# Kernel optimization log

Measured on AMD Instinct MI355X. Metric: run time of the kernel, lower is better.

## Reference

```python
import jax, jax.numpy as jnp
from jax import lax

D_MODEL = 1024
BATCH = 8
SEQ = 4096
DEPTH = 4

GRID_W = 64
CTX_LEN = 256
N_MIXERS = 3
D_FF = 2816
N_MOD = 9
ALPHA = (2 * DEPTH) ** 0.25
BETA = (8 * DEPTH) ** -0.25
LN_EPS = 1e-5

ML_INNER = 2 * D_MODEL
ML_HEADS = 4
ML_HEAD_DIM = ML_INNER // ML_HEADS
ML_QKV_BLOCK = 4
ML_CHUNK = 64
ML_CONV = 3

AT_HEADS = 16
AT_KV_HEADS = 4
AT_HEAD_DIM = 64
AT_WINDOW = 128
AT_BLOCK = 128
AT_SIDE_BLOCKS = -(-AT_WINDOW // AT_BLOCK)
ROPE_BASE = 10000.0

SC_WIDTH = 3

N_A = (DEPTH + 2) // N_MIXERS
N_B = (DEPTH + 1) // N_MIXERS
N_C = DEPTH // N_MIXERS


def layer_norm(x, g, b):
    xf = x.astype(jnp.float32)
    mu = xf.mean(-1, keepdims=True)
    var = jnp.mean(jnp.square(xf - mu), -1, keepdims=True)
    return ((xf - mu) * lax.rsqrt(var + LN_EPS) * g.astype(jnp.float32) + b.astype(jnp.float32)).astype(x.dtype)


def modulate(s, m, slot):
    return s * (1 + m[..., 3 * slot + 1, :]) + m[..., 3 * slot, :]


def gate_of(m, slot):
    return m[..., 3 * slot + 2, :]


def residual_post_norm(s, y, gate, weight, g, b):
    return layer_norm(ALPHA * s + weight * gate * y, g, b)


def swiglu(u, w_in, w_out):
    g, v = jnp.split(u @ w_in, 2, axis=-1)
    return (jax.nn.silu(g) * v) @ w_out


def dwconv_centred(u, w):
    K, C = w.shape
    return lax.conv_general_dilated(u, w[:, None, :], window_strides=(1,), padding=[(K // 2, K // 2)],
                                    dimension_numbers=('NWC', 'WIO', 'NWC'), feature_group_count=C)


def blockdiag(u, w):
    nblk, bs, _ = w.shape
    return jnp.einsum('blnc,ncd->blnd', u.reshape(u.shape[:2] + (nblk, bs)), w).reshape(u.shape)


def axial_rope(n_tokens, head_dim):
    rows_n = n_tokens // GRID_W
    rows = jnp.repeat(jnp.arange(rows_n), GRID_W).astype(jnp.float32)
    cols = jnp.tile(jnp.arange(GRID_W), rows_n).astype(jnp.float32)
    axis_dim = head_dim // 2
    freqs = ROPE_BASE ** (-jnp.arange(0, axis_dim, 2, dtype=jnp.float32) / axis_dim)
    ang = jnp.concatenate([rows[:, None] * freqs, cols[:, None] * freqs], axis=-1)
    return jnp.cos(ang), jnp.sin(ang)


def apply_rope(x, cos, sin):
    xf = x.astype(jnp.float32).reshape(x.shape[:-1] + (-1, 2))
    x1, x2 = xf[..., 0], xf[..., 1]
    return jnp.stack([x1 * cos - x2 * sin, x1 * sin + x2 * cos], axis=-1).reshape(x.shape).astype(x.dtype)


def sink_attend(q, k, v, mask, sink):
    G, R = q.shape[2], q.shape[3]
    s = jnp.einsum('bqgrd,bkgd->bgrqk', q, k).astype(jnp.float32)
    if mask is not None:
        s = jnp.where(mask, s, -jnp.inf)
    sk = sink.astype(jnp.float32).reshape(1, G, R, 1, 1)
    mx = jnp.maximum(s.max(-1, keepdims=True), sk)
    p = jnp.exp(s - mx)
    den = p.sum(-1, keepdims=True) + jnp.exp(sk - mx)
    return jnp.einsum('bgrqk,bkgd->bqgrd', (p / den).astype(v.dtype), v)


def window_attention(ul, uc, w_qkv, sink, w_o, ctx_out):
    B, S, _ = ul.shape
    Lc = uc.shape[1]
    H, G, d = AT_HEADS, AT_KV_HEADS, AT_HEAD_DIM
    R = H // G
    P = AT_SIDE_BLOCKS * AT_BLOCK
    nb = S // AT_BLOCK
    KW = (2 * AT_SIDE_BLOCKS + 1) * AT_BLOCK

    def proj(u):
        L = u.shape[1]
        q, k, v = jnp.split(u @ w_qkv, [H * d, (H + G) * d], axis=-1)
        return q.reshape(B, L, G, R, d) * d ** -0.5, k.reshape(B, L, G, d), v.reshape(B, L, G, d)

    ql, kl, vl = proj(ul)
    qc, kc, vc = proj(uc)
    cos, sin = axial_rope(S, d)
    ql = apply_rope(ql, cos[:, None, None], sin[:, None, None])
    kl = apply_rope(kl, cos[:, None], sin[:, None])

    def band(a):
        ab = jnp.pad(a, ((0, 0), (P, P), (0, 0), (0, 0))).reshape(B, nb + 2 * AT_SIDE_BLOCKS, AT_BLOCK, G, d)
        win = jnp.concatenate([ab[:, o:o + nb] for o in range(2 * AT_SIDE_BLOCKS + 1)], axis=2)
        return jnp.moveaxis(win, 1, 0)

    qb = jnp.moveaxis(ql.reshape(B, nb, AT_BLOCK, G, R, d), 1, 0)
    q_pos = jnp.arange(nb)[:, None] * AT_BLOCK + jnp.arange(AT_BLOCK)
    k_pos = jnp.arange(nb)[:, None] * AT_BLOCK - P + jnp.arange(KW)
    valid = ((jnp.abs(q_pos[:, :, None] - k_pos[:, None, :]) <= AT_WINDOW)
             & (k_pos >= 0)[:, None, :] & (k_pos < S)[:, None, :])
    mask = jnp.concatenate([valid, jnp.ones((nb, AT_BLOCK, Lc), dtype=bool)], axis=-1)

    def attend_block(args):
        q, kw, vw, m = args
        return sink_attend(q, jnp.concatenate([kw, kc], axis=1), jnp.concatenate([vw, vc], axis=1), m, sink)

    ol = lax.map(attend_block, (qb, band(kl), band(vl), mask))
    yl = jnp.moveaxis(ol, 0, 1).reshape(B, S, H * d) @ w_o
    yc = sink_attend(qc, kc, vc, None, sink).reshape(B, Lc, H * d) @ w_o if ctx_out else None
    return yl, yc


def mlstm_chunked(q, k, v, ig, fg, state):
    B, H, L, dh = q.shape
    T = ML_CHUNK
    nc = L // T
    k = k * dh ** -0.5
    chunk = lambda a: jnp.moveaxis(a.reshape((B, H, nc, T) + a.shape[3:]), 2, 0)
    logf = jax.nn.log_sigmoid(fg)
    causal = jnp.tril(jnp.ones((T, T), dtype=bool))

    def step(carry, inp):
        C, n, m = carry
        qc, kc, vc, ic, lf = inp
        b = jnp.cumsum(lf, axis=-1)
        g = b[..., -1]
        d_intra = jnp.where(causal, b[..., :, None] - b[..., None, :] + ic[..., None, :], -jnp.inf)
        d_inter = b + m[..., None]
        m_t = jnp.maximum(d_inter, d_intra.max(-1))
        w_intra = jnp.einsum('bhtd,bhsd->bhts', qc, kc) * jnp.exp(d_intra - m_t[..., None])
        w_inter = jnp.exp(d_inter - m_t)
        num = jnp.einsum('bhts,bhse->bhte', w_intra, vc) + w_inter[..., None] * jnp.einsum('bhtd,bhde->bhte', qc, C)
        den = w_intra.sum(-1) + w_inter * jnp.einsum('bhtd,bhd->bht', qc, n)
        h = num / jnp.maximum(jnp.abs(den), jnp.exp(-m_t))[..., None]
        a = g[..., None] - b + ic
        m_new = jnp.maximum(g + m, a.max(-1))
        w_s = jnp.exp(a - m_new[..., None])
        decay = jnp.exp(g + m - m_new)
        C = decay[..., None, None] * C + jnp.einsum('bhsd,bhse->bhde', kc * w_s[..., None], vc)
        n = decay[..., None] * n + jnp.einsum('bhs,bhsd->bhd', w_s, kc)
        return (C, n, m_new), h

    state, hs = lax.scan(step, state, (chunk(q), chunk(k), chunk(v), chunk(ig), chunk(logf)))
    return state, jnp.moveaxis(hs, 0, 2).reshape(B, H, L, dh)


def mlstm_mixer(ul, uc, w_up, conv_w, conv_b, w_qkv, w_if, b_if, skip, norm_g, w_down, ctx_out):
    E, H, dh = ML_INNER, ML_HEADS, ML_HEAD_DIM
    B = ul.shape[0]

    def prep(u):
        L = u.shape[1]
        xm, z = jnp.split(u @ w_up, 2, axis=-1)
        xc = jax.nn.silu(dwconv_centred(xm, conv_w) + conv_b)
        q, k, v = blockdiag(xc, w_qkv[0]), blockdiag(xc, w_qkv[1]), blockdiag(xm, w_qkv[2])
        gates = (jnp.einsum('ble,xeg->xbgl', q, w_if[:, :E]) + jnp.einsum('ble,xeg->xbgl', k, w_if[:, E:2 * E])
                 + jnp.einsum('ble,xeg->xbgl', v, w_if[:, 2 * E:])).astype(jnp.float32) \
            + b_if.astype(jnp.float32)[:, None, :, None]
        heads = lambda a: a.reshape(B, L, H, dh).transpose(0, 2, 1, 3).astype(jnp.float32)
        return xc, z, heads(q), heads(k), heads(v), gates

    p_c, p_l = prep(uc), prep(ul)
    zero = (jnp.zeros((B, H, dh, dh), jnp.float32), jnp.zeros((B, H, dh), jnp.float32), jnp.zeros((B, H), jnp.float32))

    def scan_dir(p, direction, state):
        q, k, v, gates = p[2:]
        ig, fg = gates[direction, :, :H], gates[direction, :, H:]
        if direction == 1:
            q, k, v, ig, fg = [jnp.flip(a, axis=2) for a in (q, k, v, ig, fg)]
        state, h = mlstm_chunked(q, k, v, ig, fg, state)
        return state, (jnp.flip(h, axis=2) if direction == 1 else h)

    st_f, hc_f = scan_dir(p_c, 0, zero)
    st_b, hc_b = scan_dir(p_c, 1, zero)
    _, hl_f = scan_dir(p_l, 0, st_f)
    _, hl_b = scan_dir(p_l, 1, st_b)

    def finish(p, h):
        xc, z = p[0], p[1]
        L = xc.shape[1]
        h = jax.nn.sigmoid(z.astype(jnp.float32)).reshape(B, L, H, dh) * h.transpose(0, 2, 1, 3)
        mu = h.mean(-1, keepdims=True)
        var = jnp.mean(jnp.square(h - mu), -1, keepdims=True)
        h = ((h - mu) * lax.rsqrt(var + LN_EPS) * norm_g.astype(jnp.float32).reshape(H, dh)).reshape(B, L, E)
        return (h.astype(xc.dtype) + skip * xc) @ w_down

    return finish(p_l, hl_f + hl_b), (finish(p_c, hc_f + hc_b) if ctx_out else None)


def short_conv_mixer(u, w_in, conv_w, w_out):
    bg, cg, xt = jnp.split(u @ w_in, 3, axis=-1)
    return (bg * dwconv_centred(cg * xt, conv_w)) @ w_out


def setup_inputs(seed: int = 0) -> dict:
    key = jax.random.key(seed)
    ks = jax.random.split(key, 26)
    f32 = jnp.float32
    nrm = lambda k, shape, s: jax.random.normal(k, shape, f32) * s
    D, E, H, F = D_MODEL, ML_INNER, ML_HEADS, D_FF
    at_cols = (AT_HEADS + 2 * AT_KV_HEADS) * AT_HEAD_DIM
    ml_b_if = jnp.concatenate([nrm(ks[15], (N_A, 2, H), 0.1),
                               jnp.linspace(3.0, 6.0, H, dtype=f32) + nrm(ks[16], (N_A, 2, H), 0.1)], axis=-1)
    return {
        'x': nrm(ks[0], (BATCH, SEQ, D), 1.0),
        'c': nrm(ks[1], (BATCH, D), 1.0),
        'ctx': nrm(ks[2], (BATCH, CTX_LEN, D), 1.0),
        'c_ctx': nrm(ks[3], (D,), 1.0),
        'mod_w': nrm(ks[4], (DEPTH, D, N_MOD * D), 0.5 * D ** -0.5),
        'mod_b': nrm(ks[5], (DEPTH, N_MOD * D), 0.02),
        'ln_g': 1.0 + nrm(ks[6], (DEPTH, 3, D), 0.02),
        'ln_b': nrm(ks[7], (DEPTH, 3, D), 0.02),
        'ffn_w_in': nrm(ks[8], (DEPTH, 2, D, 2 * F), D ** -0.5),
        'ffn_w_out': nrm(ks[9], (DEPTH, 2, F, D), BETA * F ** -0.5),
        'ml_w_up': nrm(ks[10], (N_A, D, 2 * E), D ** -0.5),
        'ml_conv_w': nrm(ks[11], (N_A, ML_CONV, E), ML_CONV ** -0.5),
        'ml_conv_b': nrm(ks[12], (N_A, E), 0.02),
        'ml_w_qkv': nrm(ks[13], (N_A, 3, E // ML_QKV_BLOCK, ML_QKV_BLOCK, ML_QKV_BLOCK), ML_QKV_BLOCK ** -0.5),
        'ml_w_if': nrm(ks[14], (N_A, 2, 3 * E, 2 * H), 0.1 * (3 * E) ** -0.5),
        'ml_b_if': ml_b_if,
        'ml_skip': 1.0 + nrm(ks[17], (N_A, E), 0.02),
        'ml_norm_g': 1.0 + nrm(ks[18], (N_A, E), 0.02),
        'ml_w_down': nrm(ks[19], (N_A, E, D), BETA * E ** -0.5),
        'at_w_qkv': nrm(ks[20], (N_B, D, at_cols), D ** -0.5),
# ... rest of the reference not shown
```

## Files before the change

### kernel.hip

```cpp
#include <hip/hip_runtime.h>
#include <hip/hip_cooperative_groups.h>
#include <cstdio>
#include <cstdint>
namespace cg = cooperative_groups;

typedef unsigned short bf16_t;
typedef short bf16x8 __attribute__((ext_vector_type(8)));
typedef short bf16x4 __attribute__((ext_vector_type(4)));
typedef float f32x4 __attribute__((ext_vector_type(4)));
typedef unsigned u32x2 __attribute__((ext_vector_type(2)));
typedef unsigned u32x4 __attribute__((ext_vector_type(4)));

constexpr int D = 1024, NB = 8, SEQ = 4096, LC = 256, DEPTH = 4, FF = 2816, EI = 2048, DH = 512;
constexpr int NLAT = NB * SEQ, NCTX = NB * LC, MROWS = NLAT + NCTX;
constexpr int TOKB = LC + SEQ;
constexpr int NCH = TOKB / 64;
constexpr int GB = 2, NG = NB / GB, RG = GB * TOKB;
constexpr int NSEQ = GB * 8;
constexpr float ALPHA = 1.681792830507429f, LN_EPS = 1e-5f;
constexpr int LDS_BYTES = 144 * 1024;

constexpr size_t al256(size_t x) { return (x + 255) & ~(size_t)255; }
constexpr size_t O_WFI = 0;
constexpr size_t O_WFO = O_WFI + (size_t)8 * 5632 * 1024 * 2;
// ... 399 lines not shown
      wv[i] = IN(13)[((size_t)(j * 3 + 2) * 512 + blk) * 16 + i];
    }
    const int tok0 = ch * 64, seg_lo = tok0 < LC ? 0 : LC, seg_hi = tok0 < LC ? LC : TOKB;
    for (int tt = 0; tt < 8; ++tt) {
      const int tl = tq + 8 * tt, tok = tok0 + tl;
      float xm[3][4];
#pragma unroll
      for (int k = 0; k < 3; ++k) {
        const int t2 = tok + k - 1;
        if (t2 >= seg_lo && t2 < seg_hi) {
          const u32x2 r = *(const u32x2*)(XZ + (size_t)ml_lrow(bl, t2) * 4096 + f0);
          xm[k][0] = bflo(r.x); xm[k][1] = bfhi(r.x); xm[k][2] = bflo(r.y); xm[k][3] = bfhi(r.y);
        } else { xm[k][0] = xm[k][1] = xm[k][2] = xm[k][3] = 0.f; }
      }
      float xc[4], q[4], kk[4], vv[4];
#pragma unroll
      for (int c = 0; c < 4; ++c) xc[c] = silu_f(cw[0][c] * xm[0][c] + cw[1][c] * xm[1][c] + cw[2][c] * xm[2][c] + cb[c]);
#pragma unroll
      for (int d2 = 0; d2 < 4; ++d2) {
        q[d2] = xc[0] * wq[d2] + xc[1] * wq[4 + d2] + xc[2] * wq[8 + d2] + xc[3] * wq[12 + d2];
        kk[d2] = xc[0] * wk[d2] + xc[1] * wk[4 + d2] + xc[2] * wk[8 + d2] + xc[3] * wk[12 + d2];
        vv[d2] = xm[1][0] * wv[d2] + xm[1][1] * wv[4 + d2] + xm[1][2] * wv[8 + d2] + xm[1][3] * wv[12 + d2];
      }
      const size_t lr = ml_lrow(bl, tok);
      u32x2 oq, ok, ov; oq.x = pk2(q[0], q[1]); oq.y = pk2(q[2], q[3]); ok.x = pk2(kk[0], kk[1]); ok.y = pk2(kk[2], kk[3]); ov.x = pk2(vv[0], vv[1]); ov.y = pk2(vv[2], vv[3]);
      *(u32x2*)(QK + lr * 4096 + f0) = oq;
      *(u32x2*)(QK + lr * 4096 + 2048 + f0) = ok;
      const int fl = blk_l * 4;
      lk[(fl + 0) * 72 + tl] = (bf16_t)(ok.x & 0xffff); lk[(fl + 1) * 72 + tl] = (bf16_t)(ok.x >> 16); lk[(fl + 2) * 72 + tl] = (bf16_t)(ok.y & 0xffff); lk[(fl + 3) * 72 + tl] = (bf16_t)(ok.y >> 16);
      lv[(fl + 0) * 72 + tl] = (bf16_t)(ov.x & 0xffff); lv[(fl + 1) * 72 + tl] = (bf16_t)(ov.x >> 16); lv[(fl + 2) * 72 + tl] = (bf16_t)(ov.y & 0xffff); lv[(fl + 3) * 72 + tl] = (bf16_t)(ov.y >> 16);
    }
    __syncthreads();
    {
      const int arr = tid >> 8, fr_ = tid & 255;
      const bf16_t* src = (arr ? lv : lk) + fr_ * 72;
      bf16_t* dst = (arr ? VT : KT) + ((size_t)bl * EI + slab * 256 + fr_) * TOKB + tok0;
#pragma unroll
      for (int i = 0; i < 8; ++i) *(u32x4*)(dst + 8 * i) = *(const u32x4*)(src + 8 * i);
    }
    __syncthreads();
  }
}

__device__ __forceinline__ void ml_gates(const Params& p, const Ctx& cx, int j) {
  const int tid = cx.tid, lane = tid & 63, wave = tid >> 6, fr = lane & 15, fq = lane >> 4;
  char* ws = cx.ws;
  const bf16_t* XZ = (const bf16_t*)(ws + O_XZ); const bf16_t* QK = (const bf16_t*)(ws + O_QK);
  const bf16_t* WG = (const bf16_t*)(ws + O_WG) + (size_t)j * 16 * 6144;
  float* BL = (float*)(ws + O_BL); float* IG = (float*)(ws + O_IG);
  float* GC = (float*)(ws + O_GC); float* AC = GC + NSEQ * NCH;
  float* part = (float*)lds_raw;
  float* gl = part + 8 * 64 * 16;
  for (int u = cx.bid; u < GB * NCH; u += cx.nb) {
    const int bl = u / NCH, nc = u % NCH, tok0 = nc * 64;
    f32x4 acc[4];
#pragma unroll
    for (int m = 0; m < 4; ++m) acc[m] = (f32x4){0.f, 0.f, 0.f, 0.f};
    size_t lr[4];
#pragma unroll
    for (int m = 0; m < 4; ++m) lr[m] = ml_lrow(bl, tok0 + m * 16 + fr);
#pragma unroll 4
    for (int ks = wave * 24; ks < wave * 24 + 24; ++ks) {
      const int k = ks * 32 + fq * 8;
      const bf16x8 bfr = *(const bf16x8*)(WG + (size_t)fr * 6144 + k);
#pragma unroll
      for (int m = 0; m < 4; ++m) {
        const bf16_t* ap = k < 4096 ? QK + lr[m] * 4096 + k : XZ + lr[m] * 4096 + (k - 4096);
        const bf16x8 afr = *(const bf16x8*)ap;
        acc[m] = MFMA16(afr, bfr, acc[m]);
      }
    }
#pragma unroll
    for (int m = 0; m < 4; ++m)
#pragma unroll
      for (int jj = 0; jj < 4; ++jj) part[(wave * 64 + m * 16 + 4 * fq + jj) * 16 + fr] = acc[m][jj];
    __syncthreads();
    for (int i = tid; i < 1024; i += 512) {
      float s = IN(15)[(size_t)j * 16 + (i & 15)];
#pragma unroll
      for (int w = 0; w < 8; ++w) s += part[w * 1024 + i];
      gl[(i >> 4) * 17 + (i & 15)] = s;
    }
    __syncthreads();
    if (tid < 8) {
      const int x = tid >> 2, h = tid & 3, seq = (bl * 2 + x) * 4 + h;
      float b = 0.f, mx = -3.0e38f;
      for (int pp = 0; pp < 64; ++pp) {
        const int tl = x == 0 ? pp : 63 - pp;
        const float ig = gl[tl * 17 + x * 8 + h], fg = gl[tl * 17 + x * 8 + 4 + h];
        const float lf = fg > 0.f ? -__logf(1.f + __expf(-fg)) : fg - __logf(1.f + __expf(fg));
        b += lf;
        BL[(size_t)seq * TOKB + tok0 + tl] = b; IG[(size_t)seq * TOKB + tok0 + tl] = ig;
        mx = fmaxf(mx, ig - b);
      }
      GC[seq * NCH + nc] = b; AC[seq * NCH + nc] = b + mx;
    }
    __syncthreads();
  }
}

__device__ __forceinline__ void ml_s(const Params& p, const Ctx& cx) {
  const int tid = cx.tid, lane = tid & 63, wave = tid >> 6, fr = lane & 15, fq = lane >> 4;
  char* ws = cx.ws;
  const bf16_t* QK = (const bf16_t*)(ws + O_QK);
  bf16_t* SP = (bf16_t*)(ws + O_SP);
  const float* BL = (const float*)(ws + O_BL); const float* IG = (const float*)(ws + O_IG);
  float* WIN = (float*)(ws + O_WIN); float* FLO = (float*)(ws + O_FLO); float* DEN = (float*)(ws + O_DEN); float* WSS = (float*)(ws + O_WSS);
  const float* GC = (const float*)(ws + O_GC); const float* AC = GC + NSEQ * NCH; float* DEC = (float*)(ws + O_GC) + 2 * NSEQ * NCH;
  float* sb_ = (float*)lds_raw; float* si_ = sb_ + 64; float* smt = si_ + 64; float* sden = smt + 64;
  for (int u = cx.bid; u < NSEQ * NCH; u += cx.nb) {
    const int seq = u / NCH, st = u % NCH, x = (seq >> 2) & 1, h = seq & 3, bl = seq >> 3;
    const int nc = ml_nchunk(x, st), tok0 = nc * 64;
    if (wave == 0) {
      const int nl0 = ml_nchunk(x, lane), nl1 = ml_nchunk(x, 64 + (lane & 3));
      const float g0 = GC[seq * NCH + nl0], a0 = AC[seq * NCH + nl0], g1 = GC[seq * NCH + nl1], a1 = AC[seq * NCH + nl1];
      float mc = 0.f;
      for (int s2 = 0; s2 < st; ++s2) {
        const float gg = __int_as_float(__builtin_amdgcn_readlane(__float_as_int(s2 < 64 ? g0 : g1), s2 & 63));
        const float aa = __int_as_float(__builtin_amdgcn_readlane(__float_as_int(s2 < 64 ? a0 : a1), s2 & 63));
        mc = fmaxf(gg + mc, aa);
      }
      const float gc = GC[seq * NCH + nc], ac = AC[seq * NCH + nc];
      const float mnew = fmaxf(gc + mc, ac);
      const int tl = x == 0 ? lane : 63 - lane;
      const float b = BL[(size_t)seq * TOKB + tok0 + tl], ig = IG[(size_t)seq * TOKB + tok0 + tl];
      float cm = ig - b;
#pragma unroll
      for (int o = 1; o < 64; o <<= 1) { const float t2 = shi(cm, lane - o); if (lane >= o) cm = fmaxf(cm, t2); }
      const float mt = b + fmaxf(mc, cm);
      sb_[tl] = b; si_[tl] = ig; smt[tl] = mt;
      WIN[(size_t)seq * TOKB + tok0 + tl] = __expf(b + mc - mt);
      FLO[(size_t)seq * TOKB + tok0 + tl] = __expf(-mt);
      WSS[(size_t)seq * TOKB + tok0 + tl] = __expf(gc - b + ig - mnew);
      if (lane == 0) DEC[seq * NCH + nc] = __expf(gc + mc - mnew);
    }
    __syncthreads();
    const int sbk = wave >> 1;
    const bf16_t* kp = QK + (size_t)ml_lrow(bl, tok0 + sbk * 16 + fr) * 4096 + 2048 + h * DH + fq * 8;
    const bf16_t* qp0 = QK + (size_t)ml_lrow(bl, tok0 + (2 * (wave & 1)) * 16 + fr) * 4096 + h * DH + fq * 8;
    const bf16_t* qp1 = QK + (size_t)ml_lrow(bl, tok0 + (2 * (wave & 1) + 1) * 16 + fr) * 4096 + h * DH + fq * 8;
    f32x4 a0 = {0.f, 0.f, 0.f, 0.f}, a1 = {0.f, 0.f, 0.f, 0.f};
#pragma unroll 4
    for (int ks = 0; ks < 16; ++ks) {
      const bf16x8 kf = *(const bf16x8*)(kp + ks * 32), q0 = *(const bf16x8*)(qp0 + ks * 32), q1 = *(const bf16x8*)(qp1 + ks * 32);
      a0 = MFMA16(kf, q0, a0); a1 = MFMA16(kf, q1, a1);
    }
    bf16_t* spu = SP + (size_t)(seq * NCH + nc) * 4096;
#pragma unroll
    for (int tbi = 0; tbi < 2; ++tbi) {
      const int t = (2 * (wave & 1) + tbi) * 16 + fr;
      const f32x4 a = tbi ? a1 : a0;
      const float bt = sb_[t], mt = smt[t];
      float vals[4];
#pragma unroll
      for (int jj = 0; jj < 4; ++jj) {
        const int s = sbk * 16 + 4 * fq + jj;
        const bool ok = x == 0 ? (s <= t) : (s >= t);
        vals[jj] = ok ? a[jj] * __expf(bt - sb_[s] + si_[s] - mt) : 0.f;
      }
      u32x2 o; o.x = pk2(vals[0], vals[1]); o.y = pk2(vals[2], vals[3]);
      *(u32x2*)(spu + t * 64 + sbk * 16 + 4 * fq) = o;
      float ds = (bflo(o.x) + bfhi(o.x)) + (bflo(o.y) + bfhi(o.y));
      ds += shx(ds, 16, lane); ds += shx(ds, 32, lane);
      if (fq == 0) sden[sbk * 64 + t] = ds;
    }
    __syncthreads();
    if (tid < 64) DEN[(size_t)seq * TOKB + tok0 + tid] = (sden[tid] + sden[64 + tid]) + (sden[128 + tid] + sden[192 + tid]);
    __syncthreads();
  }
}

constexpr int NEB = 2, NSL = 512 / (16 * NEB);
__device__ __forceinline__ void ml_m2(const Params& p, const Ctx& cx) {
  const int tid = cx.tid, lane = tid & 63, wave = tid >> 6, fr = lane & 15, fq = lane >> 4;
  char* ws = cx.ws;
  const bf16_t* QK = (const bf16_t*)(ws + O_QK); const bf16_t* KT = (const bf16_t*)(ws + O_KT); const bf16_t* VT = (const bf16_t*)(ws + O_VT);
  const bf16_t* SP = (const bf16_t*)(ws + O_SP);
  bf16_t* HD = (bf16_t*)(ws + O_HD);
  const float* WIN = (const float*)(ws + O_WIN); const float* FLO = (const float*)(ws + O_FLO); const float* DEN = (const float*)(ws + O_DEN); const float* WSS = (const float*)(ws + O_WSS);
  const float* DEC = (const float*)(ws + O_GC) + 2 * NSEQ * NCH;
  f32x4* red = (f32x4*)lds_raw;
  f32x4* rn = (f32x4*)(lds_raw + 131072);
  for (int idx = cx.bid >> 3; idx < 2 * NSL; idx += cx.nb >> 3) {
    const int seq = (cx.bid & 7) * 2 + idx / NSL, es = idx % NSL, x = (seq >> 2) & 1, h = seq & 3, bl = seq >> 3;
    const int d0 = wave * 64, e0 = es * 16 * NEB;
    f32x4 C[4][NEB + 1];
#pragma unroll
    for (int a = 0; a < 4; ++a)
#pragma unroll
      for (int b = 0; b < NEB + 1; ++b) C[a][b] = (f32x4){0.f, 0.f, 0.f, 0.f};
    const int tbo = wave >> 1, ebo = __builtin_amdgcn_readfirstlane(wave & 1);
    bf16x8 qc[4][2], kf[4][2], sf0, sf1;
    u32x4 vr[NEB][2];
    f32x4 wv[2][2];
#define M2_LOAD_Q(ST) do { const int _t0 = ml_nchunk(x, (ST)) * 64; _Pragma("unroll") for (int tb = 0; tb < 4; ++tb) { \
        const bf16_t* qp = QK + (size_t)ml_lrow(bl, _t0 + tb * 16 + fr) * 4096 + h * DH + d0 + 4 * fq; \
        qc[tb][0] = mk8(*(const u32x2*)(qp), *(const u32x2*)(qp + 16)); qc[tb][1] = mk8(*(const u32x2*)(qp + 32), *(const u32x2*)(qp + 48)); } } while (0)
#define M2_LOAD_KV(ST) do { const int _nc = ml_nchunk(x, (ST)), _t0 = _nc * 64; \
        _Pragma("unroll") for (int db = 0; db < 4; ++db) { const bf16_t* kp = KT + ((size_t)bl * EI + h * DH + d0 + db * 16 + fr) * TOKB + _t0 + 8 * fq; \
          kf[db][0] = *(const bf16x8*)kp; kf[db][1] = *(const bf16x8*)(kp + 32); } \
        _Pragma("unroll") for (int eb = 0; eb < NEB; ++eb) { const bf16_t* vp = VT + ((size_t)bl * EI + h * DH + e0 + eb * 16 + fr) * TOKB + _t0 + 8 * fq; \
          vr[eb][0] = *(const u32x4*)vp; vr[eb][1] = *(const u32x4*)(vp + 32); } \
        _Pragma("unroll") for (int ks = 0; ks < 2; ++ks) { const float* wp = WSS + (size_t)seq * TOKB + _t0 + 32 * ks + 8 * fq; \
          wv[ks][0] = *(const f32x4*)wp; wv[ks][1] = *(const f32x4*)(wp + 4); } \
        const bf16_t* sp = SP + (size_t)(seq * NCH + _nc) * 4096 + (tbo * 16 + fr) * 64 + 8 * fq; \
        sf0 = *(const bf16x8*)sp; sf1 = *(const bf16x8*)(sp + 32); } while (0)
    M2_LOAD_Q(0); M2_LOAD_KV(0);
    for (int st = 0; st < NCH; ++st) {
      const int nc = ml_nchunk(x, st), tok0 = nc * 64, stn = st + 1 < NCH ? st + 1 : st;
      const size_t tix = (size_t)seq * TOKB + tok0 + tbo * 16 + 4 * fq;
      const f32x4 win = *(const f32x4*)(WIN + tix), flo = *(const f32x4*)(FLO + tix), deni = *(const f32x4*)(DEN + tix);
      const float decay = DEC[seq * NCH + nc];
#pragma unroll
      for (int eb = 0; eb < NEB + 1; ++eb) {
        bf16x8 cb0, cb1;
        { const f32x4 lo = C[0][eb], hi = C[1][eb]; cb0 = mk8((u32x4){pk2(lo[0], lo[1]), pk2(lo[2], lo[3]), pk2(hi[0], hi[1]), pk2(hi[2], hi[3])}); }
        { const f32x4 lo = C[2][eb], hi = C[3][eb]; cb1 = mk8((u32x4){pk2(lo[0], lo[1]), pk2(lo[2], lo[3]), pk2(hi[0], hi[1]), pk2(hi[2], hi[3])}); }
        f32x4 pa[4];
#pragma unroll
        for (int tb = 0; tb < 4; ++tb) pa[tb] = MFMA16(qc[tb][0], cb0, ((f32x4){0.f, 0.f, 0.f, 0.f}));
#pragma unroll
        for (int tb = 0; tb < 4; ++tb) pa[tb] = MFMA16(qc[tb][1], cb1, pa[tb]);
#pragma unroll
        for (int tb = 0; tb < 4; ++tb) {
          if (eb < NEB) red[((wave * 4 + tb) * NEB + eb) * 64 + lane] = pa[tb];
          else if (fr == 0) rn[(wave * 4 + tb) * 4 + fq] = pa[tb];
        }
      }
      M2_LOAD_Q(stn);
      f32x4 oi = {0.f, 0.f, 0.f, 0.f};
#pragma unroll
      for (int eb = 0; eb < NEB + 1; ++eb) {
        bf16x8 vw0, vw1;
        if (eb < NEB) {
          const u32x4 r0 = vr[eb][0], r1 = vr[eb][1];
          if (eb == ebo) { oi = MFMA16(sf0, mk8(r0), oi); oi = MFMA16(sf1, mk8(r1), oi); }
          vw0 = mk8((u32x4){pk2(bflo(r0.x) * wv[0][0][0], bfhi(r0.x) * wv[0][0][1]), pk2(bflo(r0.y) * wv[0][0][2], bfhi(r0.y) * wv[0][0][3]),
                            pk2(bflo(r0.z) * wv[0][1][0], bfhi(r0.z) * wv[0][1][1]), pk2(bflo(r0.w) * wv[0][1][2], bfhi(r0.w) * wv[0][1][3])});
          vw1 = mk8((u32x4){pk2(bflo(r1.x) * wv[1][0][0], bfhi(r1.x) * wv[1][0][1]), pk2(bflo(r1.y) * wv[1][0][2], bfhi(r1.y) * wv[1][0][3]),
                            pk2(bflo(r1.z) * wv[1][1][0], bfhi(r1.z) * wv[1][1][1]), pk2(bflo(r1.w) * wv[1][1][2], bfhi(r1.w) * wv[1][1][3])});
        } else {
          vw0 = mk8((u32x4){pk2(wv[0][0][0], wv[0][0][1]), pk2(wv[0][0][2], wv[0][0][3]), pk2(wv[0][1][0], wv[0][1][1]), pk2(wv[0][1][2], wv[0][1][3])});
          vw1 = mk8((u32x4){pk2(wv[1][0][0], wv[1][0][1]), pk2(wv[1][0][2], wv[1][0][3]), pk2(wv[1][1][0], wv[1][1][1]), pk2(wv[1][1][2], wv[1][1][3])});
        }
#pragma unroll
        for (int db = 0; db < 4; ++db) {
          f32x4 c = C[db][eb] * decay;
          c = MFMA16(kf[db][0], vw0, c); c = MFMA16(kf[db][1], vw1, c);
          C[db][eb] = c;
        }
      }
// ... 205 lines not shown
    float accv[8];
#pragma unroll
    for (int e = 0; e < 8; ++e) accv[e] = 0.f;
#pragma unroll
    for (int k = 0; k < 3; ++k) {
      const int pp = pos + k - 1;
      if (pp < 0 || pp >= seglen) continue;
      const bf16_t* rp = ACT + (size_t)(row + k - 1) * 3072;
      const u32x4 cgv = *(const u32x4*)(rp + 1024 + c0), xtv = *(const u32x4*)(rp + 2048 + c0);
      const unsigned cu[4] = {cgv.x, cgv.y, cgv.z, cgv.w}, xu[4] = {xtv.x, xtv.y, xtv.z, xtv.w};
#pragma unroll
      for (int e = 0; e < 4; ++e) {
        accv[2 * e] += cw[k * D + c0 + 2 * e] * (bflo(cu[e]) * bflo(xu[e]));
        accv[2 * e + 1] += cw[k * D + c0 + 2 * e + 1] * (bfhi(cu[e]) * bfhi(xu[e]));
      }
    }
    const u32x4 bgv = *(const u32x4*)(ACT + (size_t)row * 3072 + c0);
    const unsigned bu[4] = {bgv.x, bgv.y, bgv.z, bgv.w};
    u32x4 o;
    o.x = pk2(bflo(bu[0]) * accv[0], bfhi(bu[0]) * accv[1]); o.y = pk2(bflo(bu[1]) * accv[2], bfhi(bu[1]) * accv[3]);
    o.z = pk2(bflo(bu[2]) * accv[4], bfhi(bu[2]) * accv[5]); o.w = pk2(bflo(bu[3]) * accv[6], bfhi(bu[3]) * accv[7]);
    *(u32x4*)(O + (size_t)row * D + c0) = o;
  }
}

#define XB_TMO      128
#define XB_XCNT(j)  (256  + 64 * (j))
#define XB_XSUB(j)  (1280 + 64 * (j))
#define XB_XGEN(j)  (2304 + 64 * (j))
#define XB_TOP      3328
#define XB_TOPGEN   3392
#define XCD_BAR_WORDS 3456
#define XB_SPIN_CAP (1u << 18)
__device__ __forceinline__ unsigned xb_ld(unsigned* p)              { return __hip_atomic_load(p, __ATOMIC_RELAXED, __HIP_MEMORY_SCOPE_AGENT); }
__device__ __forceinline__ unsigned xb_add(unsigned* p, unsigned v) { return __hip_atomic_fetch_add(p, v, __ATOMIC_RELAXED, __HIP_MEMORY_SCOPE_AGENT); }
__device__ __forceinline__ unsigned xb_xcc_id() { return (unsigned)__builtin_amdgcn_s_getreg((3 << 11) | 20) & 0xFu; }
#define XB_SPIN(cond, bar) do { unsigned _sp = 0; while (cond) { __builtin_amdgcn_s_sleep(1); \
    if ((++_sp & 255u) == 0u) { if (xb_ld(&(bar)[XB_TMO])) break; if (_sp > XB_SPIN_CAP) { atomicAdd(&(bar)[XB_TMO], 1u); break; } } } } while (0)
__device__ __forceinline__ void xcd_barrier_complete(unsigned* bar, unsigned x, unsigned& nloc, unsigned& nx) {
  const unsigned G = gridDim.x;
  unsigned sum, cnt, mine, sp = 0u;
  for (;;) {
    sum = 0u; cnt = 0u; mine = 0u;
#pragma unroll
    for (unsigned j = 0; j < 16; ++j) { const unsigned c = xb_ld(&bar[XB_XCNT(j)]); sum += c; cnt += (c > 0u) ? 1u : 0u; mine = (j == x) ? c : mine; }
    if (sum == G) break;
    __builtin_amdgcn_s_sleep(1);
    if ((++sp & 255u) == 0u) { if (xb_ld(&bar[XB_TMO])) break; if (sp > XB_SPIN_CAP) { atomicAdd(&bar[XB_TMO], 1u); break; } }
  }
  nloc = mine > 0u ? mine : 1u; nx = cnt > 0u ? cnt : 1u;
}
__device__ __forceinline__ void xcd_barrier(unsigned* bar, unsigned x, volatile LAS unsigned* st) {
  asm volatile("s_waitcnt vmcnt(0)" ::: "memory");
  __syncthreads();
  if (threadIdx.x == 0) {
    __builtin_amdgcn_s_waitcnt(0);
    unsigned nloc = st[0], nx = st[1];
    if (nloc == 0u) { xcd_barrier_complete(bar, x, nloc, nx); st[0] = nloc; st[1] = nx; }
    const unsigned old = xb_add(&bar[XB_XSUB(x)], 1u);
    const unsigned gen = old / nloc;
    if (old + 1u == (gen + 1u) * nloc) {
      __builtin_amdgcn_fence(__ATOMIC_RELEASE, "agent");
      asm volatile("s_waitcnt vmcnt(0)" ::: "memory");
      const unsigned og = xb_add(&bar[XB_TOP], 1u);
      const unsigned tg = og / nx;
      if (og + 1u == (tg + 1u) * nx) xb_add(&bar[XB_TOPGEN], 1u);
      else XB_SPIN(xb_ld(&bar[XB_TOPGEN]) == tg, bar);
      __builtin_amdgcn_fence(__ATOMIC_ACQUIRE, "agent");
      xb_add(&bar[XB_XGEN(x)], 1u);
      asm volatile("s_waitcnt vmcnt(0)" ::: "memory");
    } else {
      XB_SPIN(xb_ld(&bar[XB_XGEN(x)]) == gen, bar);
      __builtin_amdgcn_fence(__ATOMIC_ACQUIRE, "agent");
      asm volatile("s_waitcnt vmcnt(0)" ::: "memory");
    }
  }
  __syncthreads();
}

#ifndef ENMASK
#define ENMASK 0xffff
#endif
#define EN(i) ((ENMASK >> (i)) & 1)
enum { OP_PRO = 0, OP_LN0, OP_LN1, OP_LNF, OP_FFI, OP_FFO, OP_UP, OP_M0, OP_GAT, OP_S, OP_M2, OP_FIN, OP_DN, OP_AQ, OP_APREP, OP_ACORE, OP_AO, OP_SI, OP_SCONV, OP_SO };
__global__ void __launch_bounds__(512) fwd_megakernel(Params p) {
  cg::grid_group grid = cg::this_grid();
  const int wave_s = __builtin_amdgcn_readfirstlane((int)threadIdx.x >> 6);
  volatile LAS unsigned* xst = (volatile LAS unsigned*)((LAS unsigned char*)lds_raw + (LDS_BYTES - 16));
  if (threadIdx.x == 0) { xst[0] = 0u; xst[1] = 0u; }
  __syncthreads();
  unsigned* xbar = (unsigned*)(p.ws + O_BAR);
  const unsigned xcc = xb_xcc_id();
  if (threadIdx.x == 0) (void)xb_add(&xbar[XB_XCNT(xcc)], 1u);
#ifdef DUP_OP
  int rep = 0;
#endif
  for (int ph = 0; ph < p.nph; ++ph) {
    const unsigned w = p.prog[ph];
    const int op = w & 255, a = (w >> 8) & 255, b = (w >> 16) & 255, c = (w >> 24) & 255;
#define MKCTX int z; asm volatile("s_mov_b32 %0, 0" : "=s"(z)); \
    GAS char* wsq = (GAS char*)p.ws; GAS float* outq = (GAS float*)p.out; int bidq = (int)blockIdx.x, nbq = (int)gridDim.x; \
    asm volatile("" : "+s"(wsq), "+s"(outq), "+s"(bidq), "+s"(nbq)); \
    const Ctx cx{wave_s * 64 + (int)__builtin_amdgcn_mbcnt_hi(~0u, __builtin_amdgcn_mbcnt_lo(~0u, (unsigned)z)), bidq, nbq, z, (char*)wsq, (float*)outq};
    if (EN(0) && op == OP_PRO) { MKCTX prologue(p, cx); }
    else if (EN(1) && op == OP_LN0) { MKCTX lnmod_phase<0>(p, cx, 0, 0, 0); }
    else if (EN(1) && op == OP_LN1) { MKCTX lnmod_phase<1>(p, cx, a, b, c); }
    else if (EN(1) && op == OP_LNF) { MKCTX lnmod_phase<2>(p, cx, a, 0, 0); }
    else if (EN(2) && op == OP_M0) { MKCTX ml_m0(p, cx, a); }
    else if (EN(3) && op == OP_GAT) { MKCTX ml_gates(p, cx, a); }
    else if (EN(4) && op == OP_S) { MKCTX ml_s(p, cx); }
    else if (EN(5) && op == OP_M2) { MKCTX ml_m2(p, cx); }
    else if (EN(6) && op == OP_FIN) { MKCTX ml_fin(p, cx, a); }
    else if (EN(7) && op == OP_APREP) { MKCTX at_prep(p, cx); }
    else if (EN(8) && op == OP_ACORE) { MKCTX at_core(p, cx); }
    else if (EN(9) && op == OP_SCONV) { MKCTX sc_conv(p, cx); }
    else if (EN(10)) {
      MKCTX
      char* ws = cx.ws;
      const RowMap idm{0, 0, 1 << 30};
      bf16_t* U = (bf16_t*)(ws + O_U); bf16_t* ACT = (bf16_t*)(ws + O_ACT);
      const float* MODT = (const float*)(ws + O_MODT);
      const bf16_t* A = U; const bf16_t* Bt; int K = 1024, nM = MROWS / 256, nN; RowMap am = idm, cm = idm;
      Epi E; E.kind = 2; E.O = ACT; E.ldc = 0; E.modl = MODT + (size_t)b * 9 * 9216; E.slot = 1; E.wgt = 1.0f;
      if (op == OP_FFI) { Bt = (const bf16_t*)(ws + O_WFI) + (size_t)a * 5632 * 1024; nN = 22; E.kind = 1; if (c) nM = NLAT / 256; }
      else if (op == OP_FFO) { A = ACT; Bt = (const bf16_t*)(ws + O_WFO) + (size_t)a * 1024 * 2816; K = 2816; nN = 4; E.slot = c & 3; E.wgt = 0.5f; if (c & 4) nM = NLAT / 256; }
      else if (op == OP_UP) { Bt = (const bf16_t*)(ws + O_WUP) + (size_t)a * 4096 * 1024; nM = RG / 256; nN = 16; am = RowMap{c * GB * SEQ, NLAT + c * GB * LC, GB * SEQ / 256}; E.kind = 0; E.O = (bf16_t*)(ws + O_XZ); E.ldc = 4096; }
      else if (op == OP_DN) { A = (const bf16_t*)(ws + O_FIN); Bt = (const bf16_t*)(ws + O_WDN) + (size_t)a * 1024 * 2048; K = 2048; nM = RG / 256; nN = 4; cm = RowMap{c * GB * SEQ, NLAT + c * GB * LC, GB * SEQ / 256}; }
      else if (op == OP_AQ) { Bt = (const bf16_t*)(ws + O_WAQ); nN = 6; E.kind = 0; E.ldc = 1536; }
      else if (op == OP_AO) { Bt = (const bf16_t*)(ws + O_WAO); nN = 4; }
      else if (op == OP_SI) { Bt = (const bf16_t*)(ws + O_WSI); nN = 12; E.kind = 0; E.ldc = 3072; }
      else { Bt = (const bf16_t*)(ws + O_WSO); nN = 4; }
      gemm_phase(cx, A, am, Bt, K, nM, nN, cm, E);
    }
    if (ph == 0) grid.sync(); else xcd_barrier(xbar, xcc, xst);
#ifdef DUP_OP
    if (op == DUP_OP && rep + 1 < DUP_N) { ++rep; --ph; } else rep = 0;
#endif
  }
}

static int build_program(unsigned* prog) {
  int n = 0;
  auto W = [&](int op, int a, int b, int c) { prog[n++] = (unsigned)op | ((unsigned)a << 8) | ((unsigned)b << 16) | ((unsigned)c << 24); };
  W(OP_PRO, 0, 0, 0);
  W(OP_LN0, 0, 0, 0);
  for (int layer = 0; layer < DEPTH; ++layer) {
    const int kind = layer % 3, j = layer / 3;
    W(OP_FFI, layer * 2, layer, 0); W(OP_FFO, layer * 2, layer, 0);
    W(OP_LN1, layer * 3 + 0, layer, 1);
    if (kind == 0) {
      for (int g = 0; g < NG; ++g) { W(OP_UP, j, layer, g); W(OP_M0, j, 0, 0); W(OP_GAT, j, 0, 0); W(OP_S, 0, 0, 0); W(OP_M2, 0, 0, 0); W(OP_FIN, j, 0, 0); W(OP_DN, j, layer, g); }
    } else if (kind == 1) { W(OP_AQ, 0, layer, 0); W(OP_APREP, 0, 0, 0); W(OP_ACORE, 0, 0, 0); W(OP_AO, 0, layer, 0); }
    else { W(OP_SI, 0, layer, 0); W(OP_SCONV, 0, 0, 0); W(OP_SO, 0, layer, 0); }
    W(OP_LN1, layer * 3 + 1, layer, 2);
    const int lo = (layer + 1 == DEPTH) ? 1 : 0;
    W(OP_FFI, layer * 2 + 1, layer, lo); W(OP_FFO, layer * 2 + 1, layer, 2 | (lo << 2));
    if (layer + 1 < DEPTH) W(OP_LN1, layer * 3 + 2, layer + 1, 0); else W(OP_LNF, layer * 3 + 2, 0, 0);
  }
  return n;
}

extern "C" void kernel_launch(void* const* d_in, const int* in_sizes, int n_in, void* d_out, int out_size, void* d_ws, size_t ws_size, hipStream_t stream) {
  static int grid_blocks = 0;
  if (!grid_blocks) {
    int dev = 0, cus = 0, per_cu = 0;
    (void)hipGetDevice(&dev);
    (void)hipDeviceGetAttribute(&cus, hipDeviceAttributeMultiprocessorCount, dev);
    (void)hipFuncSetAttribute((const void*)fwd_megakernel, hipFuncAttributeMaxDynamicSharedMemorySize, LDS_BYTES);
    (void)hipOccupancyMaxActiveBlocksPerMultiprocessor(&per_cu, fwd_megakernel, 512, LDS_BYTES);
    if (cus <= 0) cus = 256;
    grid_blocks = cus;
    if (ws_size < WS_END || n_in != 25) fprintf(stderr, "kernel_launch: workspace %zu < %zu or n_in %d != 25\n", ws_size, (size_t)WS_END, n_in);
    if (per_cu < 1) fprintf(stderr, "kernel_launch: occupancy query says %d blocks per CU\n", per_cu);
  }
  Params p{};
  for (int i = 0; i < 25; ++i) p.in[i] = (const float*)d_in[i];
  p.out = (float*)d_out; p.ws = (char*)d_ws;
  p.nph = build_program(p.prog);
  (void)hipMemsetAsync((char*)d_ws + O_BAR, 0, XCD_BAR_WORDS * 4, stream);
  void* args[] = {&p};
  hipError_t e = hipLaunchCooperativeKernel((void*)fwd_megakernel, dim3(grid_blocks), dim3(512), args, LDS_BYTES, stream);
  if (e != hipSuccess) fprintf(stderr, "cooperative launch failed: %s (grid %d)\n", hipGetErrorString(e), grid_blocks);
}
```

Measured before the change: 14.64 ms.

## Parallelize mLSTM gate scans per wave and fuse next-group UP GEMM with DN

The gate-preparation step now does its 64-token log-sigmoid cumulative sum and max with wave-level prefix scans across 8 waves instead of 8 serial threads. The S-matrix phase gives each wave a whole chunk (4x4 MFMA tiles), which removes block-wide syncs and the idle waves. A new OP_DNUP phase runs the next group's UP projection and the current group's DN projection in one barrier interval, with a rotated block id for DN, which removes one grid barrier per group. This adds register pressure and depends on the UP and DN GEMMs touching disjoint buffers.

Result: faster. 14.26 ms (-2.6%).

```diff
diff --git a/kernel.hip b/kernel.hip
--- a/kernel.hip
+++ b/kernel.hip
@@ -505,18 +505,19 @@
       gl[(i >> 4) * 17 + (i & 15)] = s;
     }
     __syncthreads();
-    if (tid < 8) {
-      const int x = tid >> 2, h = tid & 3, seq = (bl * 2 + x) * 4 + h;
-      float b = 0.f, mx = -3.0e38f;
-      for (int pp = 0; pp < 64; ++pp) {
-        const int tl = x == 0 ? pp : 63 - pp;
-        const float ig = gl[tl * 17 + x * 8 + h], fg = gl[tl * 17 + x * 8 + 4 + h];
-        const float lf = fg > 0.f ? -__logf(1.f + __expf(-fg)) : fg - __logf(1.f + __expf(fg));
-        b += lf;
-        BL[(size_t)seq * TOKB + tok0 + tl] = b; IG[(size_t)seq * TOKB + tok0 + tl] = ig;
-        mx = fmaxf(mx, ig - b);
-      }
-      GC[seq * NCH + nc] = b; AC[seq * NCH + nc] = b + mx;
+    {
+      const int x = wave >> 2, h = wave & 3, seq = (bl * 2 + x) * 4 + h;
+      const int tl = x == 0 ? lane : 63 - lane;
+      const float ig = gl[tl * 17 + x * 8 + h], fg = gl[tl * 17 + x * 8 + 4 + h];
+      float b = fg > 0.f ? -__logf(1.f + __expf(-fg)) : fg - __logf(1.f + __expf(fg));
+#pragma unroll
+      for (int o = 1; o < 64; o <<= 1) { const float t2 = shi(b, lane - o); if (lane >= o) b += t2; }
+      BL[(size_t)seq * TOKB + tok0 + tl] = b; IG[(size_t)seq * TOKB + tok0 + tl] = ig;
+      float mx = ig - b;
+#pragma unroll
+      for (int o = 1; o < 64; o <<= 1) mx = fmaxf(mx, shx(mx, o, lane));
+      const float g = shi(b, 63);
+      if (lane == 0) { GC[seq * NCH + nc] = g; AC[seq * NCH + nc] = g + mx; }
     }
     __syncthreads();
   }
@@ -530,66 +531,75 @@
   const float* BL = (const float*)(ws + O_BL); const float* IG = (const float*)(ws + O_IG);
   float* WIN = (float*)(ws + O_WIN); float* FLO = (float*)(ws + O_FLO); float* DEN = (float*)(ws + O_DEN); float* WSS = (float*)(ws + O_WSS);
   const float* GC = (const float*)(ws + O_GC); const float* AC = GC + NSEQ * NCH; float* DEC = (float*)(ws + O_GC) + 2 * NSEQ * NCH;
-  float* sb_ = (float*)lds_raw; float* si_ = sb_ + 64; float* smt = si_ + 64; float* sden = smt + 64;
-  for (int u = cx.bid; u < NSEQ * NCH; u += cx.nb) {
+  float* sb_ = (float*)lds_raw + wave * 256; float* si_ = sb_ + 64; float* smt = si_ + 64;
+  const int gw = cx.bid * 8 + wave, NGW = cx.nb * 8;
+  for (int u = gw; u < NSEQ * NCH; u += NGW) {
     const int seq = u / NCH, st = u % NCH, x = (seq >> 2) & 1, h = seq & 3, bl = seq >> 3;
     const int nc = ml_nchunk(x, st), tok0 = nc * 64;
-    if (wave == 0) {
-      const int nl0 = ml_nchunk(x, lane), nl1 = ml_nchunk(x, 64 + (lane & 3));
-      const float g0 = GC[seq * NCH + nl0], a0 = AC[seq * NCH + nl0], g1 = GC[seq * NCH + nl1], a1 = AC[seq * NCH + nl1];
-      float mc = 0.f;
-      for (int s2 = 0; s2 < st; ++s2) {
-        const float gg = __int_as_float(__builtin_amdgcn_readlane(__float_as_int(s2 < 64 ? g0 : g1), s2 & 63));
-        const float aa = __int_as_float(__builtin_amdgcn_readlane(__float_as_int(s2 < 64 ? a0 : a1), s2 & 63));
-        mc = fmaxf(gg + mc, aa);
-      }
-      const float gc = GC[seq * NCH + nc], ac = AC[seq * NCH + nc];
-      const float mnew = fmaxf(gc + mc, ac);
-      const int tl = x == 0 ? lane : 63 - lane;
-      const float b = BL[(size_t)seq * TOKB + tok0 + tl], ig = IG[(size_t)seq * TOKB + tok0 + tl];
-      float cm = ig - b;
-#pragma unroll
-      for (int o = 1; o < 64; o <<= 1) { const float t2 = shi(cm, lane - o); if (lane >= o) cm = fmaxf(cm, t2); }
-      const float mt = b + fmaxf(mc, cm);
-      sb_[tl] = b; si_[tl] = ig; smt[tl] = mt;
-      WIN[(size_t)seq * TOKB + tok0 + tl] = __expf(b + mc - mt);
-      FLO[(size_t)seq * TOKB + tok0 + tl] = __expf(-mt);
-      WSS[(size_t)seq * TOKB + tok0 + tl] = __expf(gc - b + ig - mnew);
-      if (lane == 0) DEC[seq * NCH + nc] = __expf(gc + mc - mnew);
-    }
-    __syncthreads();
-    const int sbk = wave >> 1;
-    const bf16_t* kp = QK + (size_t)ml_lrow(bl, tok0 + sbk * 16 + fr) * 4096 + 2048 + h * DH + fq * 8;
-    const bf16_t* qp0 = QK + (size_t)ml_lrow(bl, tok0 + (2 * (wave & 1)) * 16 + fr) * 4096 + h * DH + fq * 8;
-    const bf16_t* qp1 = QK + (size_t)ml_lrow(bl, tok0 + (2 * (wave & 1) + 1) * 16 + fr) * 4096 + h * DH + fq * 8;
-    f32x4 a0 = {0.f, 0.f, 0.f, 0.f}, a1 = {0.f, 0.f, 0.f, 0.f};
-#pragma unroll 4
+    const int nl0 = ml_nchunk(x, lane), nl1 = ml_nchunk(x, 64 + (lane & 3));
+    const float g0 = GC[seq * NCH + nl0], a0 = AC[seq * NCH + nl0], g1 = GC[seq * NCH + nl1], a1 = AC[seq * NCH + nl1];
+    const int tl = x == 0 ? lane : 63 - lane;
+    const float b = BL[(size_t)seq * TOKB + tok0 + tl], ig = IG[(size_t)seq * TOKB + tok0 + tl];
+    float mc = 0.f;
+    for (int s2 = 0; s2 < st; ++s2) {
+      const float gg = __int_as_float(__builtin_amdgcn_readlane(__float_as_int(s2 < 64 ? g0 : g1), s2 & 63));
+      const float aa = __int_as_float(__builtin_amdgcn_readlane(__float_as_int(s2 < 64 ? a0 : a1), s2 & 63));
+      mc = fmaxf(gg + mc, aa);
+    }
+    const float gc = __int_as_float(__builtin_amdgcn_readlane(__float_as_int(st < 64 ? g0 : g1), st & 63));
+    const float ac = __int_as_float(__builtin_amdgcn_readlane(__float_as_int(st < 64 ? a0 : a1), st & 63));
+    const float mnew = fmaxf(gc + mc, ac);
+    float cm = ig - b;
+#pragma unroll
+    for (int o = 1; o < 64; o <<= 1) { const float t2 = shi(cm, lane - o); if (lane >= o) cm = fmaxf(cm, t2); }
+    const float mt = b + fmaxf(mc, cm);
+    sb_[tl] = b; si_[tl] = ig; smt[tl] = mt;
+    WIN[(size_t)seq * TOKB + tok0 + tl] = __expf(b + mc - mt);
+    FLO[(size_t)seq * TOKB + tok0 + tl] = __expf(-mt);
+    WSS[(size_t)seq * TOKB + tok0 + tl] = __expf(gc - b + ig - mnew);
+    if (lane == 0) DEC[seq * NCH + nc] = __expf(gc + mc - mnew);
+    f32x4 acc[4][4];
+#pragma unroll
+    for (int a = 0; a < 4; ++a)
+#pragma unroll
+      for (int c2 = 0; c2 < 4; ++c2) acc[a][c2] = (f32x4){0.f, 0.f, 0.f, 0.f};
+    const bf16_t* rowp[4];
+#pragma unroll
+    for (int a = 0; a < 4; ++a) rowp[a] = QK + (size_t)ml_lrow(bl, tok0 + a * 16 + fr) * 4096 + h * DH + fq * 8;
+#pragma unroll 2
     for (int ks = 0; ks < 16; ++ks) {
-      const bf16x8 kf = *(const bf16x8*)(kp + ks * 32), q0 = *(const bf16x8*)(qp0 + ks * 32), q1 = *(const bf16x8*)(qp1 + ks * 32);
-      a0 = MFMA16(kf, q0, a0); a1 = MFMA16(kf, q1, a1);
-    }
+      bf16x8 kf[4], qf[4];
+#pragma unroll
+      for (int a = 0; a < 4; ++a) { kf[a] = *(const bf16x8*)(rowp[a] + 2048 + ks * 32); qf[a] = *(const bf16x8*)(rowp[a] + ks * 32); }
+#pragma unroll
+      for (int a = 0; a < 4; ++a)
+#pragma unroll
+        for (int c2 = 0; c2 < 4; ++c2) acc[a][c2] = MFMA16(kf[a], qf[c2], acc[a][c2]);
+    }
+    __builtin_amdgcn_wave_barrier(); asm volatile("s_waitcnt lgkmcnt(0)" ::: "memory");
     bf16_t* spu = SP + (size_t)(seq * NCH + nc) * 4096;
 #pragma unroll
-    for (int tbi = 0; tbi < 2; ++tbi) {
-      const int t = (2 * (wave & 1) + tbi) * 16 + fr;
-      const f32x4 a = tbi ? a1 : a0;
-      const float bt = sb_[t], mt = smt[t];
-      float vals[4];
-#pragma unroll
-      for (int jj = 0; jj < 4; ++jj) {
-        const int s = sbk * 16 + 4 * fq + jj;
-        const bool ok = x == 0 ? (s <= t) : (s >= t);
-        vals[jj] = ok ? a[jj] * __expf(bt - sb_[s] + si_[s] - mt) : 0.f;
-      }
-      u32x2 o; o.x = pk2(vals[0], vals[1]); o.y = pk2(vals[2], vals[3]);
-      *(u32x2*)(spu + t * 64 + sbk * 16 + 4 * fq) = o;
-      float ds = (bflo(o.x) + bfhi(o.x)) + (bflo(o.y) + bfhi(o.y));
-      ds += shx(ds, 16, lane); ds += shx(ds, 32, lane);
-      if (fq == 0) sden[sbk * 64 + t] = ds;
-    }
-    __syncthreads();
-    if (tid < 64) DEN[(size_t)seq * TOKB + tok0 + tid] = (sden[tid] + sden[64 + tid]) + (sden[128 + tid] + sden[192 + tid]);
-    __syncthreads();
+    for (int tb = 0; tb < 4; ++tb) {
+      const int t = tb * 16 + fr;
+      const float bt = sb_[t], mtt = smt[t];
+      float dsum = 0.f;
+#pragma unroll
+      for (int sbk = 0; sbk < 4; ++sbk) {
+        float vals[4];
+#pragma unroll
+        for (int jj = 0; jj < 4; ++jj) {
+          const int s = sbk * 16 + 4 * fq + jj;
+          const bool ok = x == 0 ? (s <= t) : (s >= t);
+          vals[jj] = ok ? acc[sbk][tb][jj] * __expf(bt - sb_[s] + si_[s] - mtt) : 0.f;
+        }
+        u32x2 o; o.x = pk2(vals[0], vals[1]); o.y = pk2(vals[2], vals[3]);
+        *(u32x2*)(spu + t * 64 + sbk * 16 + 4 * fq) = o;
+        dsum += (bflo(o.x) + bfhi(o.x)) + (bflo(o.y) + bfhi(o.y));
+      }
+      dsum += shx(dsum, 16, lane); dsum += shx(dsum, 32, lane);
+      if (fq == 0) DEN[(size_t)seq * TOKB + tok0 + t] = dsum;
+    }
+    __builtin_amdgcn_wave_barrier(); asm volatile("s_waitcnt lgkmcnt(0)" ::: "memory");
   }
 }
 
@@ -961,7 +971,7 @@
 #define ENMASK 0xffff
 #endif
 #define EN(i) ((ENMASK >> (i)) & 1)
-enum { OP_PRO = 0, OP_LN0, OP_LN1, OP_LNF, OP_FFI, OP_FFO, OP_UP, OP_M0, OP_GAT, OP_S, OP_M2, OP_FIN, OP_DN, OP_AQ, OP_APREP, OP_ACORE, OP_AO, OP_SI, OP_SCONV, OP_SO };
+enum { OP_PRO = 0, OP_LN0, OP_LN1, OP_LNF, OP_FFI, OP_FFO, OP_UP, OP_M0, OP_GAT, OP_S, OP_M2, OP_FIN, OP_DN, OP_AQ, OP_APREP, OP_ACORE, OP_AO, OP_SI, OP_SCONV, OP_SO, OP_DNUP };
 __global__ void __launch_bounds__(512) fwd_megakernel(Params p) {
   cg::grid_group grid = cg::this_grid();
   const int wave_s = __builtin_amdgcn_readfirstlane((int)threadIdx.x >> 6);
@@ -999,17 +1009,24 @@
       const RowMap idm{0, 0, 1 << 30};
       bf16_t* U = (bf16_t*)(ws + O_U); bf16_t* ACT = (bf16_t*)(ws + O_ACT);
       const float* MODT = (const float*)(ws + O_MODT);
-      const bf16_t* A = U; const bf16_t* Bt; int K = 1024, nM = MROWS / 256, nN; RowMap am = idm, cm = idm;
-      Epi E; E.kind = 2; E.O = ACT; E.ldc = 0; E.modl = MODT + (size_t)b * 9 * 9216; E.slot = 1; E.wgt = 1.0f;
-      if (op == OP_FFI) { Bt = (const bf16_t*)(ws + O_WFI) + (size_t)a * 5632 * 1024; nN = 22; E.kind = 1; if (c) nM = NLAT / 256; }
-      else if (op == OP_FFO) { A = ACT; Bt = (const bf16_t*)(ws + O_WFO) + (size_t)a * 1024 * 2816; K = 2816; nN = 4; E.slot = c & 3; E.wgt = 0.5f; if (c & 4) nM = NLAT / 256; }
-      else if (op == OP_UP) { Bt = (const bf16_t*)(ws + O_WUP) + (size_t)a * 4096 * 1024; nM = RG / 256; nN = 16; am = RowMap{c * GB * SEQ, NLAT + c * GB * LC, GB * SEQ / 256}; E.kind = 0; E.O = (bf16_t*)(ws + O_XZ); E.ldc = 4096; }
-      else if (op == OP_DN) { A = (const bf16_t*)(ws + O_FIN); Bt = (const bf16_t*)(ws + O_WDN) + (size_t)a * 1024 * 2048; K = 2048; nM = RG / 256; nN = 4; cm = RowMap{c * GB * SEQ, NLAT + c * GB * LC, GB * SEQ / 256}; }
-      else if (op == OP_AQ) { Bt = (const bf16_t*)(ws + O_WAQ); nN = 6; E.kind = 0; E.ldc = 1536; }
-      else if (op == OP_AO) { Bt = (const bf16_t*)(ws + O_WAO); nN = 4; }
-      else if (op == OP_SI) { Bt = (const bf16_t*)(ws + O_WSI); nN = 12; E.kind = 0; E.ldc = 3072; }
-      else { Bt = (const bf16_t*)(ws + O_WSO); nN = 4; }
-      gemm_phase(cx, A, am, Bt, K, nM, nN, cm, E);
+      const int nrep = op == OP_DNUP ? 2 : 1;
+      for (int rep = 0; rep < nrep; ++rep) {
+        const int op2 = op == OP_DNUP ? (rep == 0 ? (int)OP_UP : (int)OP_DN) : op;
+        const int c2 = (op == OP_DNUP && rep == 0) ? c + 1 : c;
+        Ctx cg_ = cx;
+        if (op == OP_DNUP && rep == 1) cg_.bid = (cx.bid + cx.nb - 32) % cx.nb;
+        const bf16_t* A = U; const bf16_t* Bt; int K = 1024, nM = MROWS / 256, nN; RowMap am = idm, cm = idm;
+        Epi E; E.kind = 2; E.O = ACT; E.ldc = 0; E.modl = MODT + (size_t)b * 9 * 9216; E.slot = 1; E.wgt = 1.0f;
+        if (op2 == OP_FFI) { Bt = (const bf16_t*)(ws + O_WFI) + (size_t)a * 5632 * 1024; nN = 22; E.kind = 1; if (c) nM = NLAT / 256; }
+        else if (op2 == OP_FFO) { A = ACT; Bt = (const bf16_t*)(ws + O_WFO) + (size_t)a * 1024 * 2816; K = 2816; nN = 4; E.slot = c & 3; E.wgt = 0.5f; if (c & 4) nM = NLAT / 256; }
+        else if (op2 == OP_UP) { Bt = (const bf16_t*)(ws + O_WUP) + (size_t)a * 4096 * 1024; nM = RG / 256; nN = 16; am = RowMap{c2 * GB * SEQ, NLAT + c2 * GB * LC, GB * SEQ / 256}; E.kind = 0; E.O = (bf16_t*)(ws + O_XZ); E.ldc = 4096; }
+        else if (op2 == OP_DN) { A = (const bf16_t*)(ws + O_FIN); Bt = (const bf16_t*)(ws + O_WDN) + (size_t)a * 1024 * 2048; K = 2048; nM = RG / 256; nN = 4; cm = RowMap{c2 * GB * SEQ, NLAT + c2 * GB * LC, GB * SEQ / 256}; }
+        else if (op2 == OP_AQ) { Bt = (const bf16_t*)(ws + O_WAQ); nN = 6; E.kind = 0; E.ldc = 1536; }
+        else if (op2 == OP_AO) { Bt = (const bf16_t*)(ws + O_WAO); nN = 4; }
+        else if (op2 == OP_SI) { Bt = (const bf16_t*)(ws + O_WSI); nN = 12; E.kind = 0; E.ldc = 3072; }
+        else { Bt = (const bf16_t*)(ws + O_WSO); nN = 4; }
+        gemm_phase(cg_, A, am, Bt, K, nM, nN, cm, E);
+      }
     }
     if (ph == 0) grid.sync(); else xcd_barrier(xbar, xcc, xst);
 #ifdef DUP_OP
@@ -1028,7 +1045,7 @@
     W(OP_FFI, layer * 2, layer, 0); W(OP_FFO, layer * 2, layer, 0);
     W(OP_LN1, layer * 3 + 0, layer, 1);
     if (kind == 0) {
-      for (int g = 0; g < NG; ++g) { W(OP_UP, j, layer, g); W(OP_M0, j, 0, 0); W(OP_GAT, j, 0, 0); W(OP_S, 0, 0, 0); W(OP_M2, 0, 0, 0); W(OP_FIN, j, 0, 0); W(OP_DN, j, layer, g); }
+      for (int g = 0; g < NG; ++g) { if (g == 0) W(OP_UP, j, layer, g); W(OP_M0, j, 0, 0); W(OP_GAT, j, 0, 0); W(OP_S, 0, 0, 0); W(OP_M2, 0, 0, 0); W(OP_FIN, j, 0, 0); W(g + 1 < NG ? OP_DNUP : OP_DN, j, layer, g); }
     } else if (kind == 1) { W(OP_AQ, 0, layer, 0); W(OP_APREP, 0, 0, 0); W(OP_ACORE, 0, 0, 0); W(OP_AO, 0, layer, 0); }
     else { W(OP_SI, 0, layer, 0); W(OP_SCONV, 0, 0, 0); W(OP_SO, 0, layer, 0); }
     W(OP_LN1, layer * 3 + 1, layer, 2);
```
